# Kernel optimization log

Hardware: AMD Instinct MI355X
Metric: run time of the kernel (lower is better)

The kernel has to match this reference:

```python
import math
import jax, jax.numpy as jnp
from jax import lax

D_MODEL = 2048
BATCH = 2
SEQ = 8192
DEPTH = 2

HEAD_DIM = 128
N_MOBA_HEADS = 8
N_FOX_HEADS = 8
MOBA_BLOCK = 256
MOBA_TOPK = 3
MOBA_Q_CHUNK = 64
Q_CHUNK = 128
N_DSA_HEADS = 16
DSA_Q_RANK = 512
DSA_KV_RANK = 512
IDX_HEADS = 16
IDX_DIM = 64
DSA_TOPK_MAX = 256
REL_BUCKETS = 32
REL_MAX_DIST = 128
N_BIAS_HEADS = max(N_MOBA_HEADS, N_DSA_HEADS)
D_FF_DENSE = 5632
N_EXPERTS = 8
MOE_TOPK = 2
D_FF_EXPERT = 7168
EXPERT_ROWS = 256
FORGET_BIAS_CENTER = 2.0
LN_EPS = 1e-5
RMS_EPS = 1e-6
N_EVEN = (DEPTH + 1) // 2
N_ODD = DEPTH // 2
DEEPNORM_ALPHA = (2 * DEPTH) ** 0.25
DEEPNORM_BETA = (8 * DEPTH) ** -0.25
F32 = jnp.float32


def layer_norm(x, g, b):
    xf = x.astype(F32)
    mu = jnp.mean(xf, axis=-1, keepdims=True)
    var = jnp.mean(jnp.square(xf - mu), axis=-1, keepdims=True)
    return ((xf - mu) * lax.rsqrt(var + LN_EPS) * g.astype(F32) + b.astype(F32)).astype(x.dtype)


def rms_norm(x, g):
    xf = x.astype(F32)
    return (xf * lax.rsqrt(jnp.mean(xf * xf, axis=-1, keepdims=True) + RMS_EPS) * g.astype(F32)).astype(x.dtype)


def rel_bucket(dist):
    n = jnp.maximum(dist, 0)
    exact = REL_BUCKETS // 2
    nf = jnp.maximum(n, 1).astype(F32)
    large = exact + (jnp.log(nf / exact) / math.log(REL_MAX_DIST / exact) * (REL_BUCKETS - exact)).astype(jnp.int32)
    large = jnp.minimum(large, REL_BUCKETS - 1)
    return jnp.where(n < exact, n, large)


def rel_bias_per_head(table, bucket):
    n_heads = bucket.shape[1]
    tab = table[:, :n_heads].T.astype(F32)
    hid = jnp.arange(n_heads).reshape((1, n_heads) + (1,) * (bucket.ndim - 2))
    return tab[hid, bucket]


def rel_bias_shared(table, bucket, n_heads):
    return jnp.moveaxis(table[bucket, :n_heads].astype(F32), -1, 0)


def split_heads(z, n_heads):
    b, t, _ = z.shape
    return z.reshape(b, t, n_heads, HEAD_DIM).transpose(0, 2, 1, 3)


def moba_attention(q, k, v, rel_table):
    B, H, T, Dh = q.shape
    nb = -(-T // MOBA_BLOCK)
    tp = nb * MOBA_BLOCK
    pad = ((0, 0), (0, 0), (0, tp - T), (0, 0))
    kp = jnp.pad(k, pad)
    vp = jnp.pad(v, pad)
    kb = kp.reshape(B, H, nb, MOBA_BLOCK, Dh)
    vb = vp.reshape(B, H, nb, MOBA_BLOCK, Dh)
    k_mean = jnp.mean(kb.astype(F32), axis=3)
    n_sel = min(MOBA_TOPK, nb)
    scale = Dh ** -0.5
    blk_ids = jnp.arange(nb)
    offs = jnp.arange(MOBA_BLOCK)
    gather_blocks = jax.vmap(jax.vmap(lambda blocks, idx: blocks[idx]))

    def chunk(ci):
        start = ci * MOBA_Q_CHUNK
        qc = lax.dynamic_slice_in_dim(q, start, MOBA_Q_CHUNK, axis=2)
        t = start + jnp.arange(MOBA_Q_CHUNK)
        own = start // MOBA_BLOCK
        gate = jnp.einsum('bhqd,bhnd->bhqn', qc.astype(F32), k_mean)
        gate = jnp.where(blk_ids < own, gate, -jnp.inf)
        _, sel = lax.top_k(gate, n_sel)
        valid = sel < own
        kg = gather_blocks(kb, sel)
        vg = gather_blocks(vb, sel)
        s_sel = jnp.einsum('bhqd,bhqnld->bhqnl', qc, kg).astype(F32) * scale
        pos = sel[..., None] * MOBA_BLOCK + offs
        s_sel = s_sel + rel_bias_per_head(rel_table, rel_bucket(t[:, None, None] - pos))
        s_sel = jnp.where(valid[..., None], s_sel, -jnp.inf)
        own_start = own * MOBA_BLOCK
        ko = lax.dynamic_slice_in_dim(kp, own_start, MOBA_BLOCK, axis=2)
        vo = lax.dynamic_slice_in_dim(vp, own_start, MOBA_BLOCK, axis=2)
        pos_o = own_start + offs
        s_own = jnp.einsum('bhqd,bhld->bhql', qc, ko).astype(F32) * scale + rel_bias_shared(rel_table, rel_bucket(t[:, None] - pos_o[None, :]), H)
        s_own = jnp.where(pos_o[None, :] <= t[:, None], s_own, -jnp.inf)
        logits = jnp.concatenate([s_sel.reshape(B, H, MOBA_Q_CHUNK, n_sel * MOBA_BLOCK), s_own], axis=-1)
        p = jax.nn.softmax(logits, axis=-1).astype(v.dtype)
        p_sel = p[..., :n_sel * MOBA_BLOCK].reshape(B, H, MOBA_Q_CHUNK, n_sel, MOBA_BLOCK)
        p_own = p[..., n_sel * MOBA_BLOCK:]
        return jnp.einsum('bhqnl,bhqnld->bhqd', p_sel, vg) + jnp.einsum('bhql,bhld->bhqd', p_own, vo)

    outs = lax.map(chunk, jnp.arange(T // MOBA_Q_CHUNK))
    return outs.transpose(1, 0, 3, 2, 4).reshape(B, T, H * Dh)


def forgetting_attention(q, k, v, log_f):
    B, H, T, Dh = q.shape
    csum = jnp.cumsum(log_f, axis=-1)
    scale = Dh ** -0.5
    s_pos = jnp.arange(T)

    def chunk(ci):
        start = ci * Q_CHUNK
        qc = lax.dynamic_slice_in_dim(q, start, Q_CHUNK, axis=2)
        cq = lax.dynamic_slice_in_dim(csum, start, Q_CHUNK, axis=2)
        t = start + jnp.arange(Q_CHUNK)
        s = jnp.einsum('bhqd,bhsd->bhqs', qc, k).astype(F32) * scale + (cq[..., :, None] - csum[:, :, None, :])
        s = jnp.where(s_pos[None, :] <= t[:, None], s, -jnp.inf)
        p = jax.nn.softmax(s, axis=-1).astype(v.dtype)
        return jnp.einsum('bhqs,bhsd->bhqd', p, v)

    outs = lax.map(chunk, jnp.arange(T // Q_CHUNK))
    return outs.transpose(1, 0, 3, 2, 4).reshape(B, T, H * Dh)


def moba_fox_mixer(x, w_in, b_forget, w_out, rel_table):
    wa = N_MOBA_HEADS * HEAD_DIM
    wb = N_FOX_HEADS * HEAD_DIM
    proj = x @ w_in
    cuts = [wa, 2 * wa, 3 * wa, 3 * wa + wb, 3 * wa + 2 * wb, 3 * wa + 3 * wb]
    qa, ka, va, qb, kb, vb, fb = jnp.split(proj, cuts, axis=-1)
    log_f = jax.nn.log_sigmoid(fb.astype(F32) + b_forget.astype(F32)).transpose(0, 2, 1)
    oa = moba_attention(split_heads(qa, N_MOBA_HEADS), split_heads(ka, N_MOBA_HEADS), split_heads(va, N_MOBA_HEADS), rel_table)
    ob = forgetting_attention(split_heads(qb, N_FOX_HEADS), split_heads(kb, N_FOX_HEADS), split_heads(vb, N_FOX_HEADS), log_f)
    return jnp.concatenate([oa, ob], axis=-1) @ w_out


def dsa_mixer(x, w_in, q_norm_g, kv_norm_g, w_uq, w_qidx, w_uk, w_uv, w_out, rel_table):
    B, T, _ = x.shape
    proj = x @ w_in
    c_q, c_kv, k_idx, w_idx = jnp.split(proj, [DSA_Q_RANK, DSA_Q_RANK + DSA_KV_RANK, DSA_Q_RANK + DSA_KV_RANK + IDX_DIM], axis=-1)
    c_q = rms_norm(c_q, q_norm_g)
    c_kv = rms_norm(c_kv, kv_norm_g)
    q_idx = (c_q @ w_qidx).reshape(B, T, IDX_HEADS, IDX_DIM)
    w_idx = w_idx.astype(F32) * IDX_HEADS ** -0.5
    k_sel = min(DSA_TOPK_MAX, T // 4)
    gather_rows = jax.vmap(lambda c, i: c[i])
    s_pos = jnp.arange(T)
    scale = HEAD_DIM ** -0.5

    def chunk(ci):
        start = ci * Q_CHUNK
        t = start + jnp.arange(Q_CHUNK)
        qi = lax.dynamic_slice_in_dim(q_idx, start, Q_CHUNK, axis=1)
        wi = lax.dynamic_slice_in_dim(w_idx, start, Q_CHUNK, axis=1)
        dots = jnp.einsum('bqhd,bsd->bqhs', qi, k_idx).astype(F32) * IDX_DIM ** -0.5
        score = jnp.einsum('bqhs,bqh->bqs', jax.nn.relu(dots), wi)
        score = jnp.where(s_pos[None, None, :] <= t[None, :, None], score, -jnp.inf)
        _, sel = lax.top_k(score, k_sel)
        valid = sel <= t[None, :, None]
        ckv_g = gather_rows(c_kv, sel)
        cq = lax.dynamic_slice_in_dim(c_q, start, Q_CHUNK, axis=1)
        q = (cq @ w_uq).reshape(B, Q_CHUNK, N_DSA_HEADS, HEAD_DIM)
        q_lat = jnp.einsum('bqhd,hrd->bqhr', q, w_uk)
        s = jnp.einsum('bqhr,bqkr->bhqk', q_lat, ckv_g).astype(F32) * scale
        bias = rel_table[rel_bucket(t[None, :, None] - sel), :N_DSA_HEADS].astype(F32)
        s = s + bias.transpose(0, 3, 1, 2)
        s = jnp.where(valid[:, None], s, -jnp.inf)
        p = jax.nn.softmax(s, axis=-1).astype(ckv_g.dtype)
        o_lat = jnp.einsum('bhqk,bqkr->bqhr', p, ckv_g)
        o = jnp.einsum('bqhr,hrd->bqhd', o_lat, w_uv)
        return o.reshape(B, Q_CHUNK, N_DSA_HEADS * HEAD_DIM)

    outs = lax.map(chunk, jnp.arange(T // Q_CHUNK))
    return outs.transpose(1, 0, 2, 3).reshape(B, T, N_DSA_HEADS * HEAD_DIM) @ w_out


def swiglu(x, w1, w3, w2):
    return (jax.nn.silu(x @ w1) * (x @ w3)) @ w2


def moe_swiglu(x, router, w1, w3, w2):
    B, T, D = x.shape
    N = B * T
    xf = x.reshape(N, D)
    logits = (xf @ router).astype(F32)
    top_logits, top_e = lax.top_k(logits, MOE_TOPK)
    gates = jax.nn.softmax(top_logits, axis=-1)
    n_assign = N * MOE_TOPK
    flat_e = top_e.reshape(-1).astype(jnp.int32)
    order = jnp.argsort(flat_e)
    sorted_e = flat_e[order]
    sorted_tok = (order // MOE_TOPK).astype(jnp.int32)
    counts = jnp.bincount(flat_e, length=N_EXPERTS)
    padded = (counts + EXPERT_ROWS - 1) // EXPERT_ROWS * EXPERT_ROWS
    pend = jnp.cumsum(padded)
    pstart = pend - padded
    ustart = jnp.cumsum(counts) - counts
    dest = (pstart[sorted_e] + jnp.arange(n_assign) - ustart[sorted_e]).astype(jnp.int32)
    n_rows = -(-(n_assign + N_EXPERTS * (EXPERT_ROWS - 1)) // EXPERT_ROWS) * EXPERT_ROWS
    n_blk = n_rows // EXPERT_ROWS
    row_tok = jnp.zeros((n_rows,), jnp.int32).at[dest].set(sorted_tok)
    blk_e = jnp.minimum(jnp.searchsorted(pend, jnp.arange(n_blk) * EXPERT_ROWS, side='right'), N_EXPERTS - 1)

    def expert_block(args):
        tok, e = args
        xb = xf[tok]
        h = jax.nn.silu(xb @ w1[e]) * (xb @ w3[e])
        return h @ w2[e]

    rows = lax.map(expert_block, (row_tok.reshape(n_blk, EXPERT_ROWS), blk_e)).reshape(n_rows, D)
    assign_row = jnp.zeros((n_assign,), jnp.int32).at[order].set(dest)
    y = rows[assign_row].reshape(N, MOE_TOPK, D)
    out = jnp.einsum('nkd,nk->nd', y, gates.astype(y.dtype))
    return out.reshape(B, T, D)


def setup_inputs(seed: int = 0) -> dict:
    key = jax.random.key(seed)
    keys = iter(jax.random.split(key, 48))

    def nrm(shape, scale):
# ... rest of the reference not shown
```

## Files before the change

### kernel.hip

```cpp
#include <hip/hip_runtime.h>
#include <cstdint>
#include <cstdio>

#define GAS __attribute__((address_space(1)))
#define LAS __attribute__((address_space(3)))
typedef unsigned short bf16_t;
typedef short bf16x8 __attribute__((ext_vector_type(8)));
typedef short s16x4 __attribute__((ext_vector_type(4)));
typedef float f32x2 __attribute__((ext_vector_type(2)));
typedef float f32x4 __attribute__((ext_vector_type(4)));
typedef float f32x16 __attribute__((ext_vector_type(16)));
typedef unsigned u32x2 __attribute__((ext_vector_type(2)));
typedef unsigned u32x4 __attribute__((ext_vector_type(4)));
typedef GAS unsigned gu32;
#define RLX_AGENT __ATOMIC_RELAXED, __HIP_MEMORY_SCOPE_AGENT
#define LDS_WAIT() asm volatile("s_waitcnt lgkmcnt(0)" ::: "memory")
#define VM_WAIT() asm volatile("s_waitcnt vmcnt(0)" ::: "memory")
#define SBAR() __builtin_amdgcn_sched_barrier(0)

__device__ __forceinline__ unsigned cvt_pk_bf16(float lo, float hi) { unsigned r; asm volatile("v_cvt_pk_bf16_f32 %0, %1, %2" : "=v"(r) : "v"(lo), "v"(hi)); return r; }
__device__ __forceinline__ unsigned f2bf(float f) { unsigned u = __builtin_bit_cast(unsigned, f); return (u + 0x7fffu + ((u >> 16) & 1u)) >> 16; }
__device__ __forceinline__ unsigned pk2(float lo, float hi) { return f2bf(lo) | (f2bf(hi) << 16); }
__device__ __forceinline__ float bf2f(unsigned short b) { return __builtin_bit_cast(float, ((unsigned)b) << 16); }
__device__ __forceinline__ float bflo(unsigned w) { return __builtin_bit_cast(float, w << 16); }
__device__ __forceinline__ float bfhi(unsigned w) { return __builtin_bit_cast(float, w & 0xffff0000u); }
#define WAVE_DPP(v, ctrl) __builtin_bit_cast(float, __builtin_amdgcn_mov_dpp(__builtin_bit_cast(int, v), ctrl, 0xF, 0xF, true))
#define WAVE_DPP_ROWS(old_, v, ctrl, rmask) __builtin_bit_cast(float, __builtin_amdgcn_update_dpp(__builtin_bit_cast(int, old_), __builtin_bit_cast(int, v), ctrl, rmask, 0xF, false))
__device__ __forceinline__ float wave_sum(float v) {
    v += WAVE_DPP(v, 0xB1);
    v += WAVE_DPP(v, 0x4E);
    v += WAVE_DPP(v, 0x141);
    v += WAVE_DPP(v, 0x140);
    v += WAVE_DPP_ROWS(0.0f, v, 0x142, 0xA);
    v += WAVE_DPP_ROWS(0.0f, v, 0x143, 0xC);
    return __builtin_bit_cast(float, __builtin_amdgcn_readlane(__builtin_bit_cast(int, v), 63));
}
__device__ __forceinline__ float row16_sum(float v) { v += WAVE_DPP(v, 0xB1); v += WAVE_DPP(v, 0x4E); v += WAVE_DPP(v, 0x141); v += WAVE_DPP(v, 0x140); return v; }
__device__ __forceinline__ float wave_max(float v) {
    v = fmaxf(v, WAVE_DPP(v, 0xB1)); v = fmaxf(v, WAVE_DPP(v, 0x4E)); v = fmaxf(v, WAVE_DPP(v, 0x141)); v = fmaxf(v, WAVE_DPP(v, 0x140));
    v = fmaxf(v, WAVE_DPP_ROWS(v, v, 0x142, 0xA)); v = fmaxf(v, WAVE_DPP_ROWS(v, v, 0x143, 0xC));
    return __builtin_bit_cast(float, __builtin_amdgcn_readlane(__builtin_bit_cast(int, v), 63));
}

#define XB_TMO      128
#define XB_XCNT(j)  (256  + 64 * (j))
#define XB_XSUB(j)  (1280 + 64 * (j))
#define XB_XGEN(j)  (2304 + 64 * (j))
#define XB_TOP      3328
#define XB_TOPGEN   3392
#define XCD_BAR_WORDS 3456
#define XB_SPIN_CAP (1u << 18)
__device__ __forceinline__ unsigned xb_ld(unsigned* p)              { return __hip_atomic_load(p, __ATOMIC_RELAXED, __HIP_MEMORY_SCOPE_AGENT); }
__device__ __forceinline__ unsigned xb_add(unsigned* p, unsigned v) { return __hip_atomic_fetch_add(p, v, __ATOMIC_RELAXED, __HIP_MEMORY_SCOPE_AGENT); }
__device__ __forceinline__ unsigned xb_xcc_id() { return (unsigned)__builtin_amdgcn_s_getreg((3 << 11) | 20) & 0xFu; }
#define XB_SPIN(cond, bar) do { unsigned _sp = 0; while (cond) { __builtin_amdgcn_s_sleep(1); \
    if ((++_sp & 255u) == 0u) { if (xb_ld(&(bar)[XB_TMO])) break; if (_sp > XB_SPIN_CAP) { atomicAdd(&(bar)[XB_TMO], 1u); break; } } } } while (0)
struct XcdBarrier { unsigned* bar; unsigned x; volatile LAS unsigned* st; };
__device__ __forceinline__ XcdBarrier xcd_barrier_post(unsigned* bar, volatile LAS unsigned* st, bool leader) {
    XcdBarrier b; b.bar = bar; b.x = xb_xcc_id(); b.st = st;
    if (leader) (void)xb_add(&bar[XB_XCNT(b.x)], 1u);
    return b;
}
__device__ __forceinline__ void xcd_barrier_complete(unsigned* bar, unsigned x, unsigned& nloc, unsigned& nx) {
    const unsigned G = gridDim.x * gridDim.y * gridDim.z;
    unsigned sum, cnt, mine, sp = 0u;
    for (;;) {
        sum = 0u; cnt = 0u; mine = 0u;
#pragma unroll
        for (unsigned j = 0; j < 16; ++j) { const unsigned c = xb_ld(&bar[XB_XCNT(j)]); sum += c; cnt += (c > 0u) ? 1u : 0u; mine = (j == x) ? c : mine; }
        if (sum == G) break;
        __builtin_amdgcn_s_sleep(1);
        if ((++sp & 255u) == 0u) { if (xb_ld(&bar[XB_TMO])) break; if (sp > XB_SPIN_CAP) { atomicAdd(&bar[XB_TMO], 1u); break; } }
    }
    nloc = mine > 0u ? mine : 1u; nx = cnt > 0u ? cnt : 1u;
}
__device__ __forceinline__ void xcd_barrier(const XcdBarrier& b, bool leader) {
    asm volatile("s_waitcnt vmcnt(0)" ::: "memory");
    __syncthreads();
    if (leader) {
        unsigned* bar = b.bar;
        __builtin_amdgcn_s_waitcnt(0);
        unsigned nloc = b.st[0], nx = b.st[1];
        if (nloc == 0u) { xcd_barrier_complete(bar, b.x, nloc, nx); b.st[0] = nloc; b.st[1] = nx; }
        const unsigned old = xb_add(&bar[XB_XSUB(b.x)], 1u);
        const unsigned gen = old / nloc;
        if (old + 1u == (gen + 1u) * nloc) {
            __builtin_amdgcn_fence(__ATOMIC_RELEASE, "agent");
            asm volatile("s_waitcnt vmcnt(0)" ::: "memory");
            const unsigned og = xb_add(&bar[XB_TOP], 1u);
            const unsigned tg = og / nx;
            if (og + 1u == (tg + 1u) * nx) xb_add(&bar[XB_TOPGEN], 1u);
            else XB_SPIN(xb_ld(&bar[XB_TOPGEN]) == tg, bar);
            __builtin_amdgcn_fence(__ATOMIC_ACQUIRE, "agent");
            xb_add(&bar[XB_XGEN(b.x)], 1u);
            asm volatile("s_waitcnt vmcnt(0)" ::: "memory");
        } else {
            XB_SPIN(xb_ld(&bar[XB_XGEN(b.x)]) == gen, bar);
            __builtin_amdgcn_fence(__ATOMIC_ACQUIRE, "agent");
            asm volatile("s_waitcnt vmcnt(0)" ::: "memory");
        }
    }
    __syncthreads();
}

namespace pg8 {
constexpr int BM = 256, BK = 64, HALF = 128, HTB = HALF * BK * 2, STAGE_BYTES = 8 * HTB, NXCD = 8, WGM = 8;
__host__ __device__ __forceinline__ int lds_byte(int r, int c) { const int st = (r >> 4) * 2 + (c >> 5), rr = r & 15, cc = c & 31, ob = rr * 64 + cc * 2; return st * 1024 + (ob ^ (((ob >> 9) & 1) << 5)); }
__host__ __device__ __forceinline__ void stage_rc(int b, int& R, int& C) { const int st = b / 1024, sb = b % 1024, swz = sb ^ (((sb >> 9) & 1) << 5); R = (st >> 1) * 16 + swz / 64; C = (st & 1) * 32 + (swz % 64) / 2; }
__host__ __device__ __forceinline__ int perm32(int rho) { const int n = rho >> 4, i = rho & 15; return 8 * (i >> 2) + 4 * n + (i & 3); }

struct Unit { int arow, brow, akoff, orow, ocol, nt, slab; };
struct Gemm { const bf16_t* A; const bf16_t* Bt; int lda, ldb, K; };

struct TileOrder {
    int nM, nN, nwg, G, c;
    __device__ __forceinline__ void init(int nM_, int nN_, int G_, int c_) { nM = nM_; nN = nN_; nwg = nM * nN; G = G_; c = c_; }
    __device__ __forceinline__ bool tile(int i, int& pm, int& pn) const {
        const long L = (long)i * G + c; if (L >= nwg) return false;
        int wgid = (int)L; { const int q = nwg / NXCD, r = nwg % NXCD, xcd = wgid % NXCD, off = wgid / NXCD; wgid = (xcd < r ? xcd * (q + 1) : r * (q + 1) + (xcd - r) * q) + off; }
        const int nig = WGM * nN, gid = wgid / nig, fm = gid * WGM, gsz = (nM - fm) < WGM ? (nM - fm) : WGM;
// ... 678 lines not shown
                          const LAS float* s = tile + (8 * c) * 129 + n; u32x4 o;
                          o.x = pk2(s[0 * 129], s[1 * 129]); o.y = pk2(s[2 * 129], s[3 * 129]); o.z = pk2(s[4 * 129], s[5 * 129]); o.w = pk2(s[6 * 129], s[7 * 129]);
                          *(GAS u32x4*)(Dp + ((size_t)drow * ldt_ + k0_ + 8 * c) * 2) = o; } } }
                if (!more) break;
                __syncthreads();
#pragma unroll
                for (int i = 0; i < 16; ++i) { tile[(wv + 8 * i) * 129 + ln] = v[i][0]; tile[(wv + 8 * i) * 129 + ln + 64] = v[i][1]; }
                __syncthreads();
                it = nx;
            }
        }
        __syncthreads();
#undef TILE_LOAD
#undef TILE_DECODE
        bf16_t* const W_UV = (bf16_t*)(ws + WS_WUV);
        { LAS float* scr = (LAS float*)(F.lds + F.wave * 8448); constexpr int I_UV = (512 / 64) * (128 / 32);
          for (int it = gw; it < 16 * I_UV; it += NGW) { const int h = it / I_UV, rr = it % I_UV;
              transpose_item8(I.w_uv + (size_t)h * 512 * 128, 128, 128, (unsigned char*)W_UV, 1024, 0, h * 128, scr, rr, F.lane, (h & 1) * 512, ((h & 1) ^ 1) * 512); } }
    }
    {
        const float* wuq = I.w_uq; const float* wuk = I.w_uk; bf16_t* WQ = (bf16_t*)(ws + WS_WQ1);
        constexpr float C2s = 0.08838834764831845f * LOG2E;
        const int l15 = F.lane & 15, l4 = F.lane >> 4;
        for (int it = gw; it < 16 * 16 * 16; it += NGW) {
            const int h = it >> 8, rt = (it >> 4) & 15, jt = it & 15;
            f32x4 acc[2][2] = {};
            const float* ap = wuk + ((size_t)h * 512 + rt * 32 + l15) * 128 + 4 * l4;
            const float* bp = wuq + (size_t)(jt * 32 + l15) * 2048 + h * 128 + 4 * l4;
#pragma unroll 2
            for (int J = 0; J < 8; ++J) {
                const f32x4 a0 = *(const f32x4*)(ap + 16 * J), a1 = *(const f32x4*)(ap + 16 * 128 + 16 * J), b0 = *(const f32x4*)(bp + 16 * J), b1 = *(const f32x4*)(bp + (size_t)16 * 2048 + 16 * J);
#pragma unroll
                for (int e = 0; e < 4; ++e) {
                    acc[0][0] = __builtin_amdgcn_mfma_f32_16x16x4f32(a0[e], b0[e], acc[0][0], 0, 0, 0); acc[0][1] = __builtin_amdgcn_mfma_f32_16x16x4f32(a0[e], b1[e], acc[0][1], 0, 0, 0);
                    acc[1][0] = __builtin_amdgcn_mfma_f32_16x16x4f32(a1[e], b0[e], acc[1][0], 0, 0, 0); acc[1][1] = __builtin_amdgcn_mfma_f32_16x16x4f32(a1[e], b1[e], acc[1][1], 0, 0, 0); }
            }
#pragma unroll
            for (int a = 0; a < 2; ++a)
#pragma unroll
                for (int b = 0; b < 2; ++b)
#pragma unroll
                    for (int e = 0; e < 4; ++e) { const int r = rt * 32 + a * 16 + l4 * 4 + e, j = jt * 32 + b * 16 + l15;
                        WQ[(size_t)(h * 512 + r) * 512 + j] = (bf16_t)f2bf(acc[a][b][e] * C2s); }
        }
    }
}

__device__ __forceinline__ void phase_pre0(const Ctx& F) {
    unsigned char* ws = F.ws;
    LAS float* red = (LAS float*)F.lds;
    for (int job = F.bid; job < 16 + 256; job += F.G) {
        if (job < 16) {
            const int b = job >> 3, h = job & 7; const float* lf = (const float*)(ws + SM_LOGF) + (size_t)b * T * 8 + h;
            float v[16]; float s = 0.f;
#pragma unroll
            for (int i = 0; i < 16; ++i) { s += lf[(size_t)(F.tid * 16 + i) * 8]; v[i] = s; }
            float inc = s;
#pragma unroll
            for (int o = 1; o < 64; o <<= 1) { const float t = __shfl_up(inc, o); if (F.lane >= o) inc += t; }
            if (F.lane == 63) red[F.wave] = inc;
            __syncthreads();
            float base = 0.f;
            for (int w = 0; w < F.wave; ++w) base += red[w];
            base += inc - s;
            float* cl = (float*)(ws + SM_CL2) + (size_t)job * 8192 + F.tid * 16;
#pragma unroll
            for (int i = 0; i < 16; ++i) cl[i] = (base + v[i]) * LOG2E;
            __syncthreads();
        } else {
            const int jj = job - 16;
            for (int half = 0; half < 2; ++half) {
                const int bh = jj >> 4, blk = (jj & 15) * 2 + half;
                const bf16_t* kA = (const bf16_t*)(ws + B0_QKV) + ((size_t)(1 * 16 + bh) * 8192 + blk * 256) * 128;
                const bf16_t* qB = (const bf16_t*)(ws + B0_QKV) + ((size_t)(3 * 16 + bh) * 8192 + blk * 256) * 128;
                const bf16_t* kB = (const bf16_t*)(ws + B0_QKV) + ((size_t)(4 * 16 + bh) * 8192 + blk * 256) * 128;
                const int rg = F.tid >> 4, c8 = F.tid & 15;
                float cs[8] = {0, 0, 0, 0, 0, 0, 0, 0}; float qm = 0.f, km = 0.f;
                for (int i = 0; i < 8; ++i) { const int row = rg * 8 + i;
                    const u32x4 a = *(const u32x4*)(kA + (size_t)row * 128 + c8 * 8), q = *(const u32x4*)(qB + (size_t)row * 128 + c8 * 8), k = *(const u32x4*)(kB + (size_t)row * 128 + c8 * 8);
                    float sq = 0.f, sk = 0.f;
#pragma unroll
                    for (int e = 0; e < 4; ++e) { cs[2 * e] += bflo(a[e]); cs[2 * e + 1] += bfhi(a[e]);
                        sq += bflo(q[e]) * bflo(q[e]) + bfhi(q[e]) * bfhi(q[e]); sk += bflo(k[e]) * bflo(k[e]) + bfhi(k[e]) * bfhi(k[e]); }
                    sq = row16_sum(sq); sk = row16_sum(sk);
                    qm = fmaxf(qm, sq); km = fmaxf(km, sk); }
#pragma unroll
                for (int e = 0; e < 8; ++e) red[rg * 128 + c8 * 8 + e] = cs[e];
                qm = wave_max(qm); km = wave_max(km);
                if (F.lane == 0) { red[4096 + F.wave] = qm; red[4096 + 8 + F.wave] = km; }
                __syncthreads();
                if (F.tid < 128) { float s = 0.f; for (int g = 0; g < 32; ++g) s += red[g * 128 + F.tid]; ((float*)(ws + SM_KMEAN))[((size_t)bh * 32 + blk) * 128 + F.tid] = s * (1.0f / 256.0f); }
                if (F.tid == 128) { float a = 0.f, k = 0.f; for (int w = 0; w < 8; ++w) { a = fmaxf(a, red[4096 + w]); k = fmaxf(k, red[4096 + 8 + w]); }
                    ((float*)(ws + SM_QN))[bh * 32 + blk] = a; ((float*)(ws + SM_KN))[bh * 32 + blk] = k; }
                __syncthreads();
            }
        }
    }
}

__device__ __forceinline__ int rel_bucket_dev(int n) {
    if (n < 16) return n;
    const int l = 16 + (int)(logf((float)n / 16.0f) / 2.0794415416798357f * 16.0f);
    return l > 31 ? 31 : l;
}

#define ATT_COMMON() \
    unsigned char* ws = F.ws; char* lds = (char*)F.ldsg; \
    const bf16_t* QKV = (const bf16_t*)(ws + B0_QKV); unsigned char* O = ws + B0_O; \
    LAS float* ncl = (LAS float*)(F.lds + att::OFF_NCL); LAS float* lut = (LAS float*)(F.lds + att::OFF_LUT); LAS float* kmL = (LAS float*)(F.lds + att::OFF_KM); LAS int* misc = (LAS int*)(F.lds + att::OFF_MISC); \
    const size_t TSTR = (size_t)16 * 8192 * 128; \
    const int tid0 = F.tid;
#define ATT_LANE() int tid = tid0; asm volatile("" : "+v"(tid)); const int wid = __builtin_amdgcn_readfirstlane(tid >> 6), lane = tid & 63, r32 = lane & 31, hi = lane >> 5;
__device__ __forceinline__ void phase_attn0_moba(const Ctx& F, const float* tab) {
    ATT_COMMON()
    for (int u = F.bid; u < 256; u += F.G) {
        const int bh = u >> 4, b = bh >> 3, h = bh & 7;
        for (int i = tid0; i < 129; i += NTHREADS) lut[i] = tab[rel_bucket_dev(i) * 16 + h] * LOG2E;
        const float farL = tab[31 * 16 + h] * LOG2E;
        for (int pass = 0; pass < 2; ++pass) {
            ATT_LANE()
            const int qb = pass ? 31 - (u & 15) : (u & 15), P0 = qb * 256;
            const bf16_t* Qp = QKV + 0 * TSTR + ((size_t)bh * 8192 + P0) * 128; const bf16_t* Kh = QKV + 1 * TSTR + (size_t)bh * 8192 * 128; const bf16_t* Vh = QKV + 2 * TSTR + (size_t)bh * 8192 * 128;
            for (int i = tid; i < qb * 128; i += NTHREADS) kmL[i] = ((const float*)(ws + SM_KMEAN))[(size_t)bh * 32 * 128 + i];
            bf16x8 qr[8];
#pragma unroll
            for (int d0 = 0; d0 < 8; ++d0) qr[d0] = att::load8(Qp + (size_t)(wid * 32 + r32) * 128 + d0 * 16 + hi * 8);
            __syncthreads();
            float g1 = -__builtin_inff(), g2 = g1, g3 = g1; int i1 = -1, i2 = -1, i3 = -1;
            for (int blk = 0; blk < qb; ++blk) {
                float g = 0.f; const LAS float* km = kmL + blk * 128 + hi * 8;
#pragma unroll
                for (int d0 = 0; d0 < 8; ++d0) { const f32x4 k0 = *(const LAS f32x4*)(km + d0 * 16), k1 = *(const LAS f32x4*)(km + d0 * 16 + 4); const u32x4 q = *reinterpret_cast<const u32x4*>(&qr[d0]);
                    g += bflo(q[0]) * k0[0] + bfhi(q[0]) * k0[1] + bflo(q[1]) * k0[2] + bfhi(q[1]) * k0[3] + bflo(q[2]) * k1[0] + bfhi(q[2]) * k1[1] + bflo(q[3]) * k1[2] + bfhi(q[3]) * k1[3]; }
                g += __shfl_xor(g, 32);
                if (g > g1) { g3 = g2; i3 = i2; g2 = g1; i2 = i1; g1 = g; i1 = blk; }
                else if (g > g2) { g3 = g2; i3 = i2; g2 = g; i2 = blk; }
                else if (g > g3) { g3 = g; i3 = blk; }
            }
            unsigned selmask = 1u << qb;
            if (i1 >= 0) selmask |= 1u << i1; if (i2 >= 0) selmask |= 1u << i2; if (i3 >= 0) selmask |= 1u << i3;
            att::attn_block<1, 2048>(Qp, Kh, Vh, O + ((size_t)b * 8192 + P0) * 2048 + h * 128, P0, 0, (P0 + 255) / 64 + 1, lds, ncl, 0, lut, selmask, farL, qr, tid);
        }
    }
}
__device__ __forceinline__ void phase_attn0_fox(const Ctx& F) {
    ATT_COMMON()
    for (int u = F.bid; u < 512; u += F.G) {
        ATT_LANE()
        const int bh = u >> 5, b = bh >> 3, h = bh & 7, qb = 31 - (u & 31), P0 = qb * 256;
        const float* cl2 = (const float*)(ws + SM_CL2) + (size_t)bh * 8192;
        const bf16_t* Qp = QKV + 3 * TSTR + ((size_t)bh * 8192 + P0) * 128; const bf16_t* Kh = QKV + 4 * TSTR + (size_t)bh * 8192 * 128; const bf16_t* Vh = QKV + 5 * TSTR + (size_t)bh * 8192 * 128;
        const float ref = cl2[P0];
        if (wid == 0) {
            float kmax = 0.f; for (int i = lane; i <= qb; i += 64) kmax = fmaxf(kmax, ((const float*)(ws + SM_KN))[bh * 32 + i]);
            kmax = wave_max(kmax);
            const float qmax = ((const float*)(ws + SM_QN))[bh * 32 + qb];
            const float B2 = (105.0f + 2.0f * sqrtf(qmax * kmax) * att::SCALE * 1.0001f) * LOG2E;
            const int ntile = P0 / 64; int first = ntile;
            for (int base = 0; base < ntile; base += 64) { const int J = base + lane; const bool need = (J < ntile) && (cl2[64 * J + 63] - ref <= B2);
                const unsigned long long bal = __ballot(need); if (bal) { first = base + __builtin_ctzll(bal); break; } }
            if (lane == 0) misc[0] = first;
        }
        bf16x8 qr[8];
#pragma unroll
        for (int d0 = 0; d0 < 8; ++d0) qr[d0] = att::load8(Qp + (size_t)(wid * 32 + r32) * 128 + d0 * 16 + hi * 8);
        __syncthreads();
        const int j_lo = __builtin_amdgcn_readfirstlane(misc[0]), nclbase = j_lo * 64;
        for (int k = nclbase + tid; k < P0 + 256; k += NTHREADS) ncl[k - nclbase] = ref - cl2[k];
        att::attn_block<0, 2048>(Qp, Kh, Vh, O + ((size_t)b * 8192 + P0) * 2048 + 1024 + h * 128, P0, j_lo, (P0 + 255) / 64 + 1, lds, ncl, nclbase, lut, 0u, 0.f, qr, tid);
    }
}

__device__ __forceinline__ void ln_row(const f32x4 (&v)[8], const float* g, const float* bta, int lane, f32x4 (&y)[8], float* stat = nullptr) {
    float s = 0.f;
#pragma unroll
    for (int j = 0; j < 8; ++j) s += (v[j][0] + v[j][1]) + (v[j][2] + v[j][3]);
    const float mean = wave_sum(s) * (1.f / DM); float s2 = 0.f;
#pragma unroll
    for (int j = 0; j < 8; ++j) { const f32x4 d = v[j] - mean; s2 += (d[0] * d[0] + d[1] * d[1]) + (d[2] * d[2] + d[3] * d[3]); }
    const float rstd = 1.0f / sqrtf(wave_sum(s2) * (1.f / DM) + LN_EPS);
    if (stat != nullptr && lane == 0) { stat[0] = mean; stat[1] = rstd; }
#pragma unroll
    for (int j = 0; j < 8; ++j) { const f32x4 gg = *(const f32x4*)(g + 256 * j + 4 * lane), bb = *(const f32x4*)(bta + 256 * j + 4 * lane); y[j] = (v[j] - mean) * rstd * gg + bb; }
}
template <bool OUT8>
__device__ __forceinline__ void phase_ln(const Ctx& F, const float* g, const float* bta) {
    const int gw = F.bid * NWAVES + F.wave, NGW = F.G * NWAVES;
    for (int m = gw; m < M; m += NGW) {
        GAS f32x4* xr = (GAS f32x4*)(F.out + (size_t)m * DM) + F.lane;
        f32x4 v[8], y[8];
#pragma unroll
        for (int j = 0; j < 8; ++j) v[j] = xr[64 * j];
        ln_row(v, g, bta, F.lane, y, (float*)(F.ws + SM_STAT) + 2 * (size_t)m);
        if constexpr (OUT8) { GAS unsigned* o8 = (GAS unsigned*)(F.ws + WS_XB + (size_t)m * DM) + F.lane;
#pragma unroll
            for (int j = 0; j < 8; ++j) o8[64 * j] = pg8::pk4_fp8(y[j][0], y[j][1], y[j][2], y[j][3]); }
        else { GAS u32x2* o8 = (GAS u32x2*)((bf16_t*)(F.ws + WS_XB) + (size_t)m * DM) + F.lane;
#pragma unroll
            for (int j = 0; j < 8; ++j) { u32x2 w; w.x = pk2(y[j][0], y[j][1]); w.y = pk2(y[j][2], y[j][3]); o8[64 * j] = w; } }
    }
}
__device__ __forceinline__ void phase_ln_router(const Ctx& F, const float* g, const float* bta, const float* router) {
    const int gw = F.bid * NWAVES + F.wave, NGW = F.G * NWAVES;
    LAS float* wr = (LAS float*)F.lds;
    for (int i = F.tid; i < 8 * 2048; i += NTHREADS) { const int j = i & 7, k = i >> 3; wr[j * 2048 + k] = router[(size_t)k * 8 + j]; }
    __syncthreads();
    unsigned* cnt = (unsigned*)(F.ws + WS_CTL) + CW_CNT;
    for (int m = gw; m < M; m += NGW) {
        GAS f32x4* xr = (GAS f32x4*)(F.out + (size_t)m * DM) + F.lane;
        f32x4 v[8], y[8];
#pragma unroll
        for (int j = 0; j < 8; ++j) v[j] = xr[64 * j];
        ln_row(v, g, bta, F.lane, y, (float*)(F.ws + SM_STAT) + 2 * (size_t)m);
        GAS unsigned* o8 = (GAS unsigned*)(F.ws + WS_XB + (size_t)m * DM) + F.lane;
#pragma unroll
        for (int j = 0; j < 8; ++j) o8[64 * j] = pg8::pk4_fp8(y[j][0], y[j][1], y[j][2], y[j][3]);
        float mylg = 0.f;
#pragma unroll 1
        for (int e = 0; e < 8; ++e) { float s = 0.f;
#pragma unroll
            for (int j = 0; j < 8; ++j) { const f32x4 w = *(const LAS f32x4*)(wr + e * 2048 + 256 * j + 4 * F.lane); s += y[j][0] * w[0] + y[j][1] * w[1] + y[j][2] * w[2] + y[j][3] * w[3]; }
            s = wave_sum(s); mylg = (F.lane == e) ? s : mylg; }
        float lg[8];
#pragma unroll
        for (int e = 0; e < 8; ++e) lg[e] = __builtin_bit_cast(float, __builtin_amdgcn_readlane(__builtin_bit_cast(int, mylg), e));
        if (F.lane == 0) {
            int e0 = 0; float l0 = lg[0];
#pragma unroll
            for (int e = 1; e < 8; ++e) if (lg[e] > l0) { l0 = lg[e]; e0 = e; }
            int e1 = -1; float l1 = -__builtin_inff();
#pragma unroll
            for (int e = 0; e < 8; ++e) if (e != e0 && lg[e] > l1) { l1 = lg[e]; e1 = e; }
            const float ex = expf(l1 - l0), g0 = 1.0f / (1.0f + ex), g1 = ex / (1.0f + ex);
            const unsigned p0 = __hip_atomic_fetch_add(cnt + 64 * e0, 1u, RLX_AGENT), p1 = __hip_atomic_fetch_add(cnt + 64 * e1, 1u, RLX_AGENT);
            int* rte = (int*)(F.ws + SM_RTE) + (size_t)m * 2; float* rtg = (float*)(F.ws + SM_RTG) + (size_t)m * 2; int* rtp = (int*)(F.ws + SM_RTP) + (size_t)m * 2;
            rte[0] = e0; rte[1] = e1; rtg[0] = g0; rtg[1] = g1; rtp[0] = (int)p0; rtp[1] = (int)p1;
        }
    }
}
__device__ __forceinline__ void moe_tstart(const Ctx& F, int (&ts)[9]) {
    const unsigned* cnt = (const unsigned*)(F.ws + WS_CTL) + CW_CNT; int a = 0;
#pragma unroll
    for (int e = 0; e < 8; ++e) { ts[e] = a; a += ((int)__hip_atomic_load(cnt + 64 * e, RLX_AGENT) + 255) >> 8; }
    ts[8] = a;
}
__device__ __forceinline__ void phase_gather(const Ctx& F) {
    int ts[9]; moe_tstart(F, ts);
    const int gw = F.bid * NWAVES + F.wave, NGW = F.G * NWAVES;
    const int* rte = (const int*)(F.ws + SM_RTE); const int* rtp = (const int*)(F.ws + SM_RTP); int* rrow = (int*)(F.ws + SM_ROW);
    for (int a = gw; a < 2 * M; a += NGW) {
        const int m = a >> 1, e = rte[a], p = rtp[a]; int st = 0;
#pragma unroll
        for (int j = 0; j < 8; ++j) st = (e == j) ? ts[j] : st;
        const int row = st * 256 + p;
        const GAS u32x4* src = (const GAS u32x4*)(F.ws + WS_XB + (size_t)m * DM) + F.lane;
        GAS u32x4* dst = (GAS u32x4*)(F.ws + B1_XG + (size_t)row * DM) + F.lane;
#pragma unroll
        for (int j = 0; j < 2; ++j) dst[64 * j] = src[64 * j];
        if (F.lane == 0) rrow[a] = row;
    }
}
__device__ __forceinline__ void phase_final(const Ctx& F, const float* g, const float* bta, const int S, const float* gp, const float* bp) {
    const int gw = F.bid * NWAVES + F.wave, NGW = F.G * NWAVES;
    const int* rrow = (const int*)(F.ws + SM_ROW); const float* rtg = (const float*)(F.ws + SM_RTG); const bf16_t* Y = (const bf16_t*)(F.ws + B1_Y);
    const unsigned* flags = (const unsigned*)(F.ws + WS_CTL) + CW_FLAG; const float* slabs = (const float*)(F.ws + B1_SLAB);
    for (int m = gw; m < M; m += NGW) {
        GAS f32x4* xr = (GAS f32x4*)(F.out + (size_t)m * DM) + F.lane;
        const int r0 = rrow[2 * m], r1 = rrow[2 * m + 1]; const float g0 = rtg[2 * m], g1 = rtg[2 * m + 1];
        const float pmean = ((const float*)(F.ws + SM_STAT))[2 * (size_t)m], prstd = ((const float*)(F.ws + SM_STAT))[2 * (size_t)m + 1];
        int lz = F.lane; asm volatile("" : "+v"(lz));
        const float* gpl = gp + 4 * lz; const float* bpl = bp + 4 * lz;
        const GAS u32x2* y0 = (const GAS u32x2*)(Y + (size_t)r0 * DM) + F.lane; const GAS u32x2* y1 = (const GAS u32x2*)(Y + (size_t)r1 * DM) + F.lane;
        f32x4 v[8], y[8];
        const unsigned* fl0 = flags + (r0 >> 8) * 8; const unsigned* fl1 = flags + (r1 >> 8) * 8;
#pragma unroll
        for (int j = 0; j < 8; ++j) { const f32x4 x = (xr[64 * j] - pmean) * prstd * *(const f32x4*)(gpl + 256 * j) + *(const f32x4*)(bpl + 256 * j); f32x4 fa, fc;
            const unsigned f0 = fl0[j], f1 = fl1[j];
            if (f0 == 0u) { const u32x2 a = y0[64 * j]; fa = (f32x4){bflo(a.x), bfhi(a.x), bflo(a.y), bfhi(a.y)}; }
            else { const float* sp = slabs + (size_t)(f0 - 1u) * 65536 + (size_t)(r0 & 255) * 256 + 4 * F.lane; fa = *(const f32x4*)sp; for (int s = 1; s < S; ++s) fa = fa + *(const f32x4*)(sp + (size_t)s * 65536); fa = (f32x4){bf2f((unsigned short)f2bf(fa[0])), bf2f((unsigned short)f2bf(fa[1])), bf2f((unsigned short)f2bf(fa[2])), bf2f((unsigned short)f2bf(fa[3]))}; }
            if (f1 == 0u) { const u32x2 c = y1[64 * j]; fc = (f32x4){bflo(c.x), bfhi(c.x), bflo(c.y), bfhi(c.y)}; }
            else { const float* sp = slabs + (size_t)(f1 - 1u) * 65536 + (size_t)(r1 & 255) * 256 + 4 * F.lane; fc = *(const f32x4*)sp; for (int s = 1; s < S; ++s) fc = fc + *(const f32x4*)(sp + (size_t)s * 65536); fc = (f32x4){bf2f((unsigned short)f2bf(fc[0])), bf2f((unsigned short)f2bf(fc[1])), bf2f((unsigned short)f2bf(fc[2])), bf2f((unsigned short)f2bf(fc[3]))}; }
            v[j] = x * ALPHA + (fa * g0 + fc * g1); }
        ln_row(v, g, bta, F.lane, y);
#pragma unroll
        for (int j = 0; j < 8; ++j) xr[64 * j] = y[j];
    }
}
__device__ __forceinline__ void phase_norm1(const Ctx& F, const float* gq, const float* gk) {
    const int gw = F.bid * NWAVES + F.wave, NGW = F.G * NWAVES;
    const float* proj = (const float*)(F.ws + B1_PROJ);
    for (int m = gw; m < M; m += NGW) {
        const float* pr = proj + (size_t)m * NIN1P;
        const f32x4 q0 = *(const f32x4*)(pr + 8 * F.lane), q1 = *(const f32x4*)(pr + 8 * F.lane + 4), k0 = *(const f32x4*)(pr + 512 + 8 * F.lane), k1 = *(const f32x4*)(pr + 512 + 8 * F.lane + 4);
        float sq = q0[0] * q0[0] + q0[1] * q0[1] + q0[2] * q0[2] + q0[3] * q0[3] + q1[0] * q1[0] + q1[1] * q1[1] + q1[2] * q1[2] + q1[3] * q1[3];
        float sk = k0[0] * k0[0] + k0[1] * k0[1] + k0[2] * k0[2] + k0[3] * k0[3] + k1[0] * k1[0] + k1[1] * k1[1] + k1[2] * k1[2] + k1[3] * k1[3];
        sq = wave_sum(sq); sk = wave_sum(sk);
        const float rq = 1.0f / sqrtf(sq * (1.f / 512.f) + RMS_EPS), rk = 1.0f / sqrtf(sk * (1.f / 512.f) + RMS_EPS);
        const f32x4 gq0 = *(const f32x4*)(gq + 8 * F.lane), gq1 = *(const f32x4*)(gq + 8 * F.lane + 4), gk0 = *(const f32x4*)(gk + 8 * F.lane), gk1 = *(const f32x4*)(gk + 8 * F.lane + 4);
        const f32x4 a0 = q0 * rq * gq0, a1 = q1 * rq * gq1, c0 = k0 * rk * gk0, c1 = k1 * rk * gk1;
        u32x4 w; w.x = pk2(a0[0], a0[1]); w.y = pk2(a0[2], a0[3]); w.z = pk2(a1[0], a1[1]); w.w = pk2(a1[2], a1[3]);
        *((GAS u32x4*)((bf16_t*)(F.ws + B1_CQN) + (size_t)m * 512) + F.lane) = w;
        w.x = pk2(c0[0], c0[1]); w.y = pk2(c0[2], c0[3]); w.z = pk2(c1[0], c1[1]); w.w = pk2(c1[2], c1[3]);
        *((GAS u32x4*)((bf16_t*)(F.ws + B1_CKVN) + (size_t)m * 512) + F.lane) = w;
        if (F.lane < 32) { const float a = pr[1024 + 2 * F.lane], c = pr[1024 + 2 * F.lane + 1]; ((unsigned*)((bf16_t*)(F.ws + SM_KIDX) + (size_t)m * 64))[F.lane] = pk2(a, c); }
        else if (F.lane < 48) ((float*)(F.ws + SM_WIDX))[(size_t)m * 16 + (F.lane - 32)] = pr[1088 + (F.lane - 32)];
    }
}
__device__ __forceinline__ size_t sc_row_off(int b, int t) { const int qc = t >> 7; return (size_t)b * SC_PER_BATCH + (size_t)16384 * (qc * (qc + 1) / 2) + (size_t)(t & 127) * (128 * (qc + 1)); }

__device__ __forceinline__ float relu_f(float x) { const int b = __builtin_bit_cast(int, x); return __builtin_bit_cast(float, b > 0 ? b : 0); }
__device__ __forceinline__ void phase_index(const Ctx& F, float* SC) {
    const bf16_t* QI = (const bf16_t*)(F.ws + B1_QIDX); const bf16_t* KI = (const bf16_t*)(F.ws + SM_KIDX); const float* WI = (const float*)(F.ws + SM_WIDX);
    const int tid = F.tid, lane = F.lane, l15 = lane & 15, q4 = lane >> 4, wid = F.wave;
    LAS unsigned char* ktile = F.lds + 65536;
    const int skey = tid >> 3, sch = tid & 7; const unsigned st_off = (unsigned)(skey * 128 + ((sch ^ (skey & 7)) << 4));
    unsigned rd_off[4][2];
#pragma unroll
    for (int sg = 0; sg < 4; ++sg)
#pragma unroll
        for (int s = 0; s < 2; ++s) { const int k = sg * 16 + l15, c = s * 4 + q4; rd_off[sg][s] = (unsigned)(k * 128 + ((c ^ (k & 7)) << 4)); }
    unsigned* qhead = (unsigned*)(F.ws + WS_CTL) + CW_QIDX; LAS int* qslot = (LAS int*)(F.lds + 65536 + 16384);
// ... 495 lines not shown
```

Measured before the change: 5.157 ms.

## Aggregate MoE routing counters per workgroup and prefetch next LN row

```diff
diff --git a/kernel.hip b/kernel.hip
--- a/kernel.hip
+++ b/kernel.hip
@@ -35,7 +35,6 @@
     v += WAVE_DPP_ROWS(0.0f, v, 0x143, 0xC);
     return __builtin_bit_cast(float, __builtin_amdgcn_readlane(__builtin_bit_cast(int, v), 63));
 }
-__device__ __forceinline__ float row16_sum(float v) { v += WAVE_DPP(v, 0xB1); v += WAVE_DPP(v, 0x4E); v += WAVE_DPP(v, 0x141); v += WAVE_DPP(v, 0x140); return v; }
 __device__ __forceinline__ float wave_max(float v) {
     v = fmaxf(v, WAVE_DPP(v, 0xB1)); v = fmaxf(v, WAVE_DPP(v, 0x4E)); v = fmaxf(v, WAVE_DPP(v, 0x141)); v = fmaxf(v, WAVE_DPP(v, 0x140));
     v = fmaxf(v, WAVE_DPP_ROWS(v, v, 0x142, 0xA)); v = fmaxf(v, WAVE_DPP_ROWS(v, v, 0x143, 0xC));
@@ -880,7 +879,8 @@
 #pragma unroll
                     for (int e = 0; e < 4; ++e) { cs[2 * e] += bflo(a[e]); cs[2 * e + 1] += bfhi(a[e]);
                         sq += bflo(q[e]) * bflo(q[e]) + bfhi(q[e]) * bfhi(q[e]); sk += bflo(k[e]) * bflo(k[e]) + bfhi(k[e]) * bfhi(k[e]); }
-                    sq = row16_sum(sq); sk = row16_sum(sk);
+#pragma unroll
+                    for (int o = 1; o < 16; o <<= 1) { sq += __shfl_xor(sq, o); sk += __shfl_xor(sk, o); }
                     qm = fmaxf(qm, sq); km = fmaxf(km, sk); }
 #pragma unroll
                 for (int e = 0; e < 8; ++e) red[rg * 128 + c8 * 8 + e] = cs[e];
@@ -1001,14 +1001,25 @@
 __device__ __forceinline__ void phase_ln_router(const Ctx& F, const float* g, const float* bta, const float* router) {
     const int gw = F.bid * NWAVES + F.wave, NGW = F.G * NWAVES;
     LAS float* wr = (LAS float*)F.lds;
+    LAS unsigned* lcnt = (LAS unsigned*)(F.lds + 65536);
+    LAS unsigned* rec = (LAS unsigned*)(F.lds + 65536 + 64) + F.wave * 64;
     for (int i = F.tid; i < 8 * 2048; i += NTHREADS) { const int j = i & 7, k = i >> 3; wr[j * 2048 + k] = router[(size_t)k * 8 + j]; }
+    if (F.tid < 16) lcnt[F.tid] = 0u;
     __syncthreads();
     unsigned* cnt = (unsigned*)(F.ws + WS_CTL) + CW_CNT;
-    for (int m = gw; m < M; m += NGW) {
-        GAS f32x4* xr = (GAS f32x4*)(F.out + (size_t)m * DM) + F.lane;
-        f32x4 v[8], y[8];
-#pragma unroll
-        for (int j = 0; j < 8; ++j) v[j] = xr[64 * j];
+    const int nrow = (M - gw + NGW - 1) / NGW;
+    const bool local = nrow <= 64;
+    f32x4 v[8], vn[8];
+    if (gw < M) { const GAS f32x4* xr = (const GAS f32x4*)(F.out + (size_t)gw * DM) + F.lane;
+#pragma unroll
+        for (int j = 0; j < 8; ++j) v[j] = xr[64 * j]; }
+    int ri = 0;
+    for (int m = gw; m < M; m += NGW, ++ri) {
+        const int mn = m + NGW;
+        if (mn < M) { const GAS f32x4* xn = (const GAS f32x4*)(F.out + (size_t)mn * DM) + F.lane;
+#pragma unroll
+            for (int j = 0; j < 8; ++j) vn[j] = xn[64 * j]; }
+        f32x4 y[8];
         ln_row(v, g, bta, F.lane, y, (float*)(F.ws + SM_STAT) + 2 * (size_t)m);
         GAS unsigned* o8 = (GAS unsigned*)(F.ws + WS_XB + (size_t)m * DM) + F.lane;
 #pragma unroll
@@ -1030,11 +1041,25 @@
 #pragma unroll
             for (int e = 0; e < 8; ++e) if (e != e0 && lg[e] > l1) { l1 = lg[e]; e1 = e; }
             const float ex = expf(l1 - l0), g0 = 1.0f / (1.0f + ex), g1 = ex / (1.0f + ex);
-            const unsigned p0 = __hip_atomic_fetch_add(cnt + 64 * e0, 1u, RLX_AGENT), p1 = __hip_atomic_fetch_add(cnt + 64 * e1, 1u, RLX_AGENT);
-            int* rte = (int*)(F.ws + SM_RTE) + (size_t)m * 2; float* rtg = (float*)(F.ws + SM_RTG) + (size_t)m * 2; int* rtp = (int*)(F.ws + SM_RTP) + (size_t)m * 2;
-            rte[0] = e0; rte[1] = e1; rtg[0] = g0; rtg[1] = g1; rtp[0] = (int)p0; rtp[1] = (int)p1;
-        }
-    }
+            int* rte = (int*)(F.ws + SM_RTE) + (size_t)m * 2; float* rtg = (float*)(F.ws + SM_RTG) + (size_t)m * 2;
+            rte[0] = e0; rte[1] = e1; rtg[0] = g0; rtg[1] = g1;
+            if (local) {
+                const unsigned r0 = __hip_atomic_fetch_add(lcnt + e0, 1u, __ATOMIC_RELAXED, __HIP_MEMORY_SCOPE_WORKGROUP), r1 = __hip_atomic_fetch_add(lcnt + e1, 1u, __ATOMIC_RELAXED, __HIP_MEMORY_SCOPE_WORKGROUP);
+                rec[ri] = (unsigned)e0 | ((unsigned)e1 << 4) | (r0 << 8) | (r1 << 20);
+            } else {
+                const unsigned p0 = __hip_atomic_fetch_add(cnt + 64 * e0, 1u, RLX_AGENT), p1 = __hip_atomic_fetch_add(cnt + 64 * e1, 1u, RLX_AGENT);
+                int* rtp = (int*)(F.ws + SM_RTP) + (size_t)m * 2; rtp[0] = (int)p0; rtp[1] = (int)p1;
+            }
+        }
+#pragma unroll
+        for (int j = 0; j < 8; ++j) v[j] = vn[j];
+    }
+    __syncthreads();
+    if (F.tid < 8) lcnt[8 + F.tid] = __hip_atomic_fetch_add(cnt + 64 * F.tid, lcnt[F.tid], RLX_AGENT);
+    __syncthreads();
+    if (local && F.lane < nrow) { const int m = gw + F.lane * NGW; const unsigned r = rec[F.lane];
+        int* rtp = (int*)(F.ws + SM_RTP) + (size_t)m * 2;
+        rtp[0] = (int)(lcnt[8 + (r & 15u)] + ((r >> 8) & 0xFFFu)); rtp[1] = (int)(lcnt[8 + ((r >> 4) & 15u)] + (r >> 20)); }
 }
 __device__ __forceinline__ void moe_tstart(const Ctx& F, int (&ts)[9]) {
     const unsigned* cnt = (const unsigned*)(F.ws + WS_CTL) + CW_CNT; int a = 0;
```

Measured after the change: 5.119 ms. No clear change (-0.7%).
